# Optimization experiments

Hardware: AMD Instinct MI355X
Metric: run time of the kernel (lower is better)

Reference implementation:

```python
import math
import jax, jax.numpy as jnp
from jax import lax

D_MODEL = 1024
BATCH = 32
SEQ = 256
DEPTH = 4
DEC_BATCH = 8
DEC_SEQ = 4096
PAST_LEN = 256

GRID_W = 64
N_EVEN = (DEPTH + 1) // 2
N_ODD = DEPTH // 2
A_WIDTH = D_MODEL // 2
A_GROUPS = 4
A_CH = A_WIDTH // A_GROUPS
CHUNK = 128
B_WIDTH = D_MODEL // 2
HYENA_ORDER = 2
FILTER_BANDS = 16
FILTER_EMB = 2 * FILTER_BANDS + 1
FILTER_HIDDEN = 64
IN_EVEN = 2 * A_WIDTH + (HYENA_ORDER + 1) * B_WIDTH
MIX_EVEN = A_WIDTH + B_WIDTH
MLA_HEADS = 8
Q_RANK = D_MODEL // 2
KV_RANK = D_MODEL // 4
NOPE_DIM = 128
ROPE_DIM = 64
V_DIM = 128
QK_DIM = NOPE_DIM + ROPE_DIM
ROPE_BASE = 10000.0
Q_BLOCK = 128
D_FF = ((8 * D_MODEL // 3 + 127) // 128) * 128
EPS = 1e-6


def rmsnorm(x, g):
    xf = x.astype(jnp.float32)
    y = xf * lax.rsqrt(jnp.mean(xf * xf, axis=-1, keepdims=True) + EPS)
    return (y * g.astype(jnp.float32)).astype(x.dtype)


def dwconv3(x, w, b):
    xp = jnp.pad(x, ((0, 0), (1, 1), (0, 0)))
    return xp[:, :-2] * w[0] + xp[:, 1:-1] * w[1] + xp[:, 2:] * w[2] + b


def adaln(cond, w, b):
    m = jax.nn.silu(cond) @ w + b
    return jnp.split(m[:, None, :], 6, axis=-1)


def axial_rope(x, seq_len):
    rows = seq_len // GRID_W
    row = jnp.repeat(jnp.arange(rows), GRID_W)
    col = jnp.tile(jnp.arange(GRID_W), rows)
    half = ROPE_DIM // 2
    inv = 1.0 / (ROPE_BASE ** (jnp.arange(0, half, 2, dtype=jnp.float32) / half))

    def rot(xa, pos):
        ang = pos.astype(jnp.float32)[:, None] * inv[None]
        cos = jnp.cos(ang)[None, :, None, :]
        sin = jnp.sin(ang)[None, :, None, :]
        x1, x2 = jnp.split(xa.astype(jnp.float32), 2, axis=-1)
        return jnp.concatenate([x1 * cos - x2 * sin, x2 * cos + x1 * sin], axis=-1)

    xr, xc = jnp.split(x, 2, axis=-1)
    return jnp.concatenate([rot(xr, row), rot(xc, col)], axis=-1).astype(x.dtype)


def rope_heads(x, seq_len):
    return jnp.concatenate([x[..., :NOPE_DIM], axial_rope(x[..., NOPE_DIM:], seq_len)], axis=-1)


def hyena_filters(L, w1, b1, w2, b2, w3, freq, decay):
    f32 = jnp.float32
    t = jnp.arange(L, dtype=f32)
    tn = t / L
    bands = jnp.arange(1, FILTER_BANDS + 1, dtype=f32)
    ang = (2.0 * math.pi) * tn[:, None] * bands[None]
    z = jnp.concatenate([tn[:, None], jnp.sin(ang), jnp.cos(ang)], axis=-1)
    fr = freq.astype(f32)
    h = jnp.sin(fr * (z @ w1.astype(f32) + b1.astype(f32)))
    h = jnp.sin(fr * (h @ w2.astype(f32) + b2.astype(f32)))
    h = (h @ w3.astype(f32)).reshape(L, HYENA_ORDER, B_WIDTH)
    dist = jnp.abs(t - L // 2) / L
    h = h * jnp.exp(-jnp.abs(decay.astype(f32))[None] * dist[:, None, None])
    return h / (jnp.sum(jnp.abs(h), axis=0, keepdims=True) + EPS)


def long_conv(u, h, d):
    L = u.shape[1]
    n = 2 * L
    y = jnp.fft.irfft(jnp.fft.rfft(u, n=n, axis=1) * jnp.fft.rfft(h, n=n, axis=0)[None], n=n, axis=1)
    return y[:, L // 2: L // 2 + L] + u * d.astype(jnp.float32)


def even_mixer(h, P, i):
    B, L, _ = h.shape
    p = h @ P['mix_w_in'][i]
    u, v = jnp.split(jax.nn.gelu(p[..., :2 * A_WIDTH]), 2, axis=-1)
    v = v.reshape(B, L // CHUNK, CHUNK, A_GROUPS, A_CH)
    s = jnp.einsum('gpq,bnqgc->bnpgc', P['sgu_w'][i], v) + P['sgu_b'][i].T[None, None, :, :, None]
    a_out = u * s.reshape(B, L, A_WIDTH)
    xb = dwconv3(p[..., 2 * A_WIDTH:], P['hy_conv_w'][i], P['hy_conv_b'][i]).astype(jnp.float32)
    vb, x1, x2 = jnp.split(xb, 3, axis=-1)
    filt = hyena_filters(L, P['hy_f_w1'][i], P['hy_f_b1'][i], P['hy_f_w2'][i], P['hy_f_b2'][i],
                         P['hy_f_w3'][i], P['hy_f_freq'][i], P['hy_decay'][i])
    d = P['hy_d'][i]
    z = x1 * long_conv(vb, filt[:, 0], d[0])
    z = x2 * long_conv(z, filt[:, 1], d[1])
    return jnp.concatenate([a_out, z.astype(h.dtype)], axis=-1) @ P['mix_w_out'][i]


def mla_queries(h, P, j):
    B, L, _ = h.shape
    q = (rmsnorm(h @ P['mla_w_dq'][j], P['mla_q_norm'][j]) @ P['mla_w_uq'][j]).reshape(B, L, MLA_HEADS, QK_DIM)
    return rmsnorm(q, P['mla_q_head_norm'][j])


def mla_compress(h, P, j):
    dkv = h @ P['mla_w_dkv'][j]
    return rmsnorm(dkv[..., :KV_RANK], P['mla_kv_norm'][j]), dkv[..., KV_RANK:]


def mla_expand(ckv, krope, P, j):
    B, L, _ = ckv.shape
    kv = (ckv @ P['mla_w_ukv'][j]).reshape(B, L, MLA_HEADS, NOPE_DIM + V_DIM)
    k = jnp.concatenate([kv[..., :NOPE_DIM],
                         jnp.broadcast_to(krope[:, :, None, :], (B, L, MLA_HEADS, ROPE_DIM))], axis=-1)
    return rmsnorm(k, P['mla_k_head_norm'][j]), kv[..., NOPE_DIM:]


def block_attention(q, k, v):
    B, Lq, H, Dk = q.shape
    nb = Lq // Q_BLOCK
    scale = 1.0 / math.sqrt(Dk)
    qb = q.reshape(B, nb, Q_BLOCK, H, Dk).transpose(1, 0, 2, 3, 4)

    def one(qblk):
        s = jnp.einsum('bqhd,bkhd->bhqk', qblk, k).astype(jnp.float32) * scale
        pr = jax.nn.softmax(s, axis=-1)
        return jnp.einsum('bhqk,bkhd->bqhd', pr.astype(v.dtype), v)

    out = lax.map(one, qb)
    return out.transpose(1, 0, 2, 3, 4).reshape(B, Lq, H * v.shape[-1])


def conv_ffn(h, P, l):
    up = dwconv3(h @ P['ffn_w_up'][l], P['ffn_conv_w'][l], P['ffn_conv_b'][l])
    g, u = jnp.split(up, 2, axis=-1)
    return (jax.nn.silu(g) * u) @ P['ffn_w_down'][l]


def trunk(x, cond, P, ctx_cache):
    B, L, _ = x.shape
    latent = ctx_cache is not None
    new_ckv = []
    new_kr = []
    for l in range(DEPTH):
        sh1, sc1, g1, sh2, sc2, g2 = adaln(cond, P['ada_w'][l], P['ada_b'][l])
        h = rmsnorm(x, P['norm_g'][l, 0]) * (1.0 + sc1) + sh1
        if l % 2 == 0:
            out = even_mixer(h, P, l // 2)
        else:
            j = l // 2
            q = mla_queries(h, P, j)
            ckv, kr = mla_compress(h, P, j)
            k, v = mla_expand(ckv, kr, P, j)
            if latent:
                q = rope_heads(q, L)
                k = rope_heads(k, L)
                kc, vc = mla_expand(ctx_cache[0][:, j], ctx_cache[1][:, j], P, j)
                k = jnp.concatenate([k, kc], axis=1)
                v = jnp.concatenate([v, vc], axis=1)
            else:
                new_ckv.append(ckv)
                new_kr.append(kr)
            out = block_attention(q, k, v) @ P['mla_w_o'][j]
        x = x + g1 * out
        h = rmsnorm(x, P['norm_g'][l, 1]) * (1.0 + sc2) + sh2
        x = x + g2 * conv_ffn(h, P, l)
    return x, new_ckv, new_kr


def setup_inputs(seed: int = 0) -> dict:
    key = jax.random.key(seed)
    ks = iter(jax.random.split(key, 64))

    def nrm(shape, scale):
        return jax.random.normal(next(ks), shape, jnp.float32) * scale

    def gain(shape):
        return 1.0 + nrm(shape, 0.05)

    D = D_MODEL
    return {
        'x_prompt': nrm((BATCH, SEQ, D), 1.0),
        'x_sample': nrm((DEC_BATCH, DEC_SEQ, D), 1.0),
        'cache_ckv': nrm((DEC_BATCH, N_ODD, PAST_LEN, KV_RANK), 1.0),
        'cache_krope': nrm((DEC_BATCH, N_ODD, PAST_LEN, ROPE_DIM), 1.0),
        'c': nrm((DEC_BATCH, D), 1.0),
        'c_ctx': nrm((D,), 1.0),
        'ada_w': nrm((DEPTH, D, 6 * D), 0.5 * D ** -0.5),
        'ada_b': nrm((DEPTH, 6 * D), 0.02),
        'norm_g': gain((DEPTH, 2, D)),
        'mix_w_in': nrm((N_EVEN, D, IN_EVEN), D ** -0.5),
        'sgu_w': nrm((N_EVEN, A_GROUPS, CHUNK, CHUNK), CHUNK ** -0.5),
        'sgu_b': nrm((N_EVEN, A_GROUPS, CHUNK), 0.02),
        'hy_conv_w': nrm((N_EVEN, 3, (HYENA_ORDER + 1) * B_WIDTH), 3 ** -0.5),
        'hy_conv_b': nrm((N_EVEN, (HYENA_ORDER + 1) * B_WIDTH), 0.02),
        'hy_f_w1': nrm((N_EVEN, FILTER_EMB, FILTER_HIDDEN), FILTER_EMB ** -0.5),
        'hy_f_b1': nrm((N_EVEN, FILTER_HIDDEN), 0.02),
        'hy_f_w2': nrm((N_EVEN, FILTER_HIDDEN, FILTER_HIDDEN), FILTER_HIDDEN ** -0.5),
        'hy_f_b2': nrm((N_EVEN, FILTER_HIDDEN), 0.02),
        'hy_f_w3': nrm((N_EVEN, FILTER_HIDDEN, HYENA_ORDER * B_WIDTH), FILTER_HIDDEN ** -0.5),
        'hy_f_freq': 1.0 + nrm((N_EVEN, FILTER_HIDDEN), 0.1),
        'hy_decay': jax.random.uniform(next(ks), (N_EVEN, HYENA_ORDER, B_WIDTH), jnp.float32, 3.0, 15.0),
        'hy_d': nrm((N_EVEN, HYENA_ORDER, B_WIDTH), 0.1),
        'mix_w_out': nrm((N_EVEN, MIX_EVEN, D), MIX_EVEN ** -0.5),
        'mla_w_dq': nrm((N_ODD, D, Q_RANK), D ** -0.5),
        'mla_q_norm': gain((N_ODD, Q_RANK)),
        'mla_w_uq': nrm((N_ODD, Q_RANK, MLA_HEADS * QK_DIM), Q_RANK ** -0.5),
        'mla_w_dkv': nrm((N_ODD, D, KV_RANK + ROPE_DIM), D ** -0.5),
        'mla_kv_norm': gain((N_ODD, KV_RANK)),
        'mla_w_ukv': nrm((N_ODD, KV_RANK, MLA_HEADS * (NOPE_DIM + V_DIM)), KV_RANK ** -0.5),
        'mla_q_head_norm': gain((N_ODD, QK_DIM)),
        'mla_k_head_norm': gain((N_ODD, QK_DIM)),
        'mla_w_o': nrm((N_ODD, MLA_HEADS * V_DIM, D), (MLA_HEADS * V_DIM) ** -0.5),
        'ffn_w_up': nrm((DEPTH, D, 2 * D_FF), D ** -0.5),
        'ffn_conv_w': nrm((DEPTH, 3, 2 * D_FF), 3 ** -0.5),
        'ffn_conv_b': nrm((DEPTH, 2 * D_FF), 0.02),
        'ffn_w_down': nrm((DEPTH, D_FF, D), D_FF ** -0.5),
    }


def reference(x_prompt, x_sample, cache_ckv, cache_krope, c, c_ctx,
              ada_w, ada_b, norm_g,
              mix_w_in, sgu_w, sgu_b, hy_conv_w, hy_conv_b,
              hy_f_w1, hy_f_b1, hy_f_w2, hy_f_b2, hy_f_w3, hy_f_freq, hy_decay, hy_d, mix_w_out,
              mla_w_dq, mla_q_norm, mla_w_uq, mla_w_dkv, mla_kv_norm, mla_w_ukv,
              mla_q_head_norm, mla_k_head_norm, mla_w_o,
              ffn_w_up, ffn_conv_w, ffn_conv_b, ffn_w_down):
    P = {
        'ada_w': ada_w, 'ada_b': ada_b, 'norm_g': norm_g,
        'mix_w_in': mix_w_in, 'sgu_w': sgu_w, 'sgu_b': sgu_b,
        'hy_conv_w': hy_conv_w, 'hy_conv_b': hy_conv_b,
        'hy_f_w1': hy_f_w1, 'hy_f_b1': hy_f_b1, 'hy_f_w2': hy_f_w2, 'hy_f_b2': hy_f_b2,
        'hy_f_w3': hy_f_w3, 'hy_f_freq': hy_f_freq, 'hy_decay': hy_decay, 'hy_d': hy_d,
        'mix_w_out': mix_w_out,
        'mla_w_dq': mla_w_dq, 'mla_q_norm': mla_q_norm, 'mla_w_uq': mla_w_uq,
        'mla_w_dkv': mla_w_dkv, 'mla_kv_norm': mla_kv_norm, 'mla_w_ukv': mla_w_ukv,
        'mla_q_head_norm': mla_q_head_norm, 'mla_k_head_norm': mla_k_head_norm, 'mla_w_o': mla_w_o,
        'ffn_w_up': ffn_w_up, 'ffn_conv_w': ffn_conv_w, 'ffn_conv_b': ffn_conv_b, 'ffn_w_down': ffn_w_down,
    }
    y_prompt, ckv_list, kr_list = trunk(x_prompt, c_ctx[None, :], P, None)
    new_cache_ckv = jnp.stack(ckv_list, axis=1)
    new_cache_krope = jnp.stack(kr_list, axis=1)
# ... rest of the reference not shown
```

## Files before the change

### kernel.hip

```cpp
#include <hip/hip_runtime.h>
#include <hip/hip_cooperative_groups.h>
#include <cstdio>
namespace cg = cooperative_groups;

typedef unsigned short u16;
using bf16x8 = __attribute__((ext_vector_type(8))) short;
using f32x4 = __attribute__((ext_vector_type(4))) float;
using f32x16 = __attribute__((ext_vector_type(16))) float;
#define DI __device__ __forceinline__

constexpr int T = 40960;
constexpr int TP = 8192;
constexpr int TK = 43008;
constexpr float EPS = 1e-6f;
constexpr size_t LDS_BYTES = 139264;

constexpr size_t OFF_WMIXIN = 0;
constexpr size_t OFF_WMIXOUT = OFF_WMIXIN + (size_t)2 * 2560 * 1024 * 2;
constexpr size_t OFF_WDQKV = OFF_WMIXOUT + (size_t)2 * 1024 * 1024 * 2;
constexpr size_t OFF_WUQ = OFF_WDQKV + (size_t)2 * 1024 * 1024 * 2;
constexpr size_t OFF_WUKV = OFF_WUQ + (size_t)2 * 1536 * 512 * 2;
constexpr size_t OFF_WO = OFF_WUKV + (size_t)2 * 2048 * 256 * 2;
constexpr size_t OFF_WSGU = OFF_WO + (size_t)2 * 1024 * 1024 * 2;
constexpr size_t OFF_WUP = OFF_WSGU + (size_t)2 * 4 * 128 * 128 * 2;
constexpr size_t OFF_WDOWN = OFF_WUP + (size_t)5632 * 1024 * 2;
constexpr size_t OFF_MOD = OFF_WDOWN + (size_t)1024 * 2816 * 2;
constexpr size_t OFF_FILT = OFF_MOD + (size_t)4 * 9 * 6144 * 4;
constexpr size_t OFF_H2 = OFF_FILT + (size_t)2 * 2 * 512 * 4352 * 2;
constexpr size_t OFF_EDGE = OFF_H2 + (size_t)2 * 4352 * 64 * 4;
constexpr size_t OFF_KR = OFF_EDGE + (size_t)640 * 4 * 5632 * 2;
constexpr size_t OFF_A = OFF_KR + (size_t)TK * 64 * 2;
constexpr size_t OFF_B = OFF_A + (size_t)T * 1024 * 2;
constexpr size_t OFF_BAR = OFF_B + (size_t)346030080;
constexpr size_t OFF_ROPE = OFF_BAR + 256;
constexpr size_t WS_NEED = OFF_ROPE + 64 * 16 * 8;
constexpr size_t A_H = 0, A_Z1 = 0, A_Z2 = (size_t)T * 512 * 2, A_QN = 0, A_CKV = (size_t)T * 512 * 2, A_O = 0;
constexpr size_t B_VT = 0, B_PRT = (size_t)T * 512 * 2, B_MIX = B_PRT + (size_t)T * 1536 * 2;
constexpr size_t B_DQKV = 0, B_Q = 0, B_K = (size_t)T * 1536 * 2, B_V = B_K + (size_t)TK * 1536 * 2;
constexpr size_t B_ACT = 0;
constexpr size_t VT_SAMPLE_OFF = (size_t)32 * 8 * 128 * 256;

struct Params {
  const float* in[36];
  float* out;
  char* ws;
};


constexpr int PARM_OFF = 138240;
struct PV {
  char* smem;
  DI unsigned long long ld(int k) const {
    int off = PARM_OFF + 8 * k;
    asm volatile("" : "+v"(off));
    const unsigned long long v = *(const unsigned long long*)(smem + off);
    const unsigned lo = __builtin_amdgcn_readfirstlane((unsigned)v), hi = __builtin_amdgcn_readfirstlane((unsigned)(v >> 32));
    return ((unsigned long long)hi << 32) | lo;
  }
  DI const float* in(int k) const { return (const float*)(const __attribute__((address_space(1))) float*)ld(k); }
  DI float* out() const { return (float*)(__attribute__((address_space(1))) float*)ld(36); }
  DI char* ws() const { return (char*)(__attribute__((address_space(1))) char*)ld(37); }
};

DI int TIDX() { int t = (int)__builtin_amdgcn_workitem_id_x(); asm volatile("" : "+v"(t)); return t; }
DI u16 f2bf(float x) { unsigned u = __float_as_uint(x); u += 0x7fffu + ((u >> 16) & 1u); return (u16)(u >> 16); }
DI float bf2f(u16 h) { return __uint_as_float(((unsigned)h) << 16); }
DI unsigned pack2(float a, float b) { unsigned r; asm("v_cvt_pk_bf16_f32 %0, %1, %2" : "=v"(r) : "v"(a), "v"(b)); return r; }
DI uint2 pack4(float a, float b, float c, float d) { uint2 r; r.x = pack2(a, b); r.y = pack2(c, d); return r; }
DI float lo16(unsigned w) { return __uint_as_float(w << 16); }
DI float hi16(unsigned w) { return __uint_as_float(w & 0xffff0000u); }
DI float gelu_tanh(float x) { const float y = x * (1.f + 0.044715f * x * x); return x * __builtin_amdgcn_rcpf(1.f + __builtin_amdgcn_exp2f(-2.302208198f * y)); }
DI float silu(float x) { return x * __builtin_amdgcn_rcpf(1.f + __builtin_amdgcn_exp2f(-1.4426950409f * x)); }
DI int condrow(int m) { return m < TP ? 0 : 1 + ((m - TP) >> 12); }
template <int MASK> DI float shx(float v, int lane) {
  if (MASK == 32) return __int_as_float(__builtin_amdgcn_ds_bpermute((lane ^ 32) << 2, __float_as_int(v)));
  return __int_as_float(__builtin_amdgcn_ds_swizzle(__float_as_int(v), (MASK << 10) | 0x1f));
}
DI float wave_sum(float v, int lane) {
  v += shx<32>(v, lane); v += shx<16>(v, lane); v += shx<8>(v, lane);
  v += shx<4>(v, lane); v += shx<2>(v, lane); v += shx<1>(v, lane); return v;
}
DI int opaque_i(int x) { asm volatile("" : "+s"(x)); return x; }
DI int first_unit(int base) { const int G = opaque_i((int)gridDim.x); int r = (int)blockIdx.x - (base % G); if (r < 0) r += G; return r; }
DI const float* xin_row(const PV& p, int l, int m) {
  if (l == 0) return m < TP ? p.in(0) + (size_t)m * 1024 : p.in(1) + (size_t)(m - TP) * 1024;
  return p.out() + (size_t)m * 1024;
}


DI void grid_barrier(unsigned* bar, unsigned& bar_no) {
  asm volatile("s_waitcnt vmcnt(0)" ::: "memory");
  __syncthreads();
  ++bar_no;
  if (TIDX() == 0) {
    __builtin_amdgcn_fence(__ATOMIC_RELEASE, "agent");
    asm volatile("s_waitcnt vmcnt(0)" ::: "memory");
    const unsigned target = bar_no * gridDim.x;
    __hip_atomic_fetch_add(bar, 1u, __ATOMIC_RELAXED, __HIP_MEMORY_SCOPE_AGENT);
    while (__hip_atomic_load(bar, __ATOMIC_RELAXED, __HIP_MEMORY_SCOPE_AGENT) < target) __builtin_amdgcn_s_sleep(1);
    __builtin_amdgcn_fence(__ATOMIC_ACQUIRE, "agent");
    asm volatile("s_waitcnt vmcnt(0)" ::: "memory");
  }
  __syncthreads();
}

template <int MODE>
DI int rowmap(int n, int row0) {
  if (MODE == 0) return n + row0;
  return n < 2816 ? (n >> 7) * 256 + (n & 127) : ((n - 2816) >> 7) * 256 + 128 + ((n - 2816) & 127);
}
template <int MODE>
DI void convT(const float* __restrict__ src, u16* __restrict__ dst, int K, int N, int row0, char* smem, int& base) {
  u16* tl = (u16*)smem;
  const int tid = TIDX();
  const int nN = N >> 6, nunits = (K >> 6) * nN;
  for (int u = first_unit(base); u < nunits; u += gridDim.x) {
    const int k0 = (u / nN) << 6, n0 = (u % nN) << 6;
#pragma unroll
    for (int i = 0; i < 2; ++i) {
      const int r = (tid >> 4) + 32 * i, c4 = (tid & 15) * 4;
      const float4 v = *(const float4*)(src + (size_t)(k0 + r) * N + n0 + c4);
      tl[(c4 + 0) * 72 + r] = f2bf(v.x); tl[(c4 + 1) * 72 + r] = f2bf(v.y);
      tl[(c4 + 2) * 72 + r] = f2bf(v.z); tl[(c4 + 3) * 72 + r] = f2bf(v.w);
    }
    __syncthreads();
    {
      const int n = tid >> 3, kc = (tid & 7) * 8;
      const uint4 v = *(const uint4*)(tl + n * 72 + kc);
      *(uint4*)(dst + (size_t)rowmap<MODE>(n0 + n, row0) * K + k0 + kc) = v;
    }
    __syncthreads();
  }
  base += nunits;
}

DI void convert_ffn_weights(const PV& p, int l, char* smem, int& base) {
  convT<1>(p.in(32) + (size_t)l * 1024 * 5632, (u16*)(p.ws() + OFF_WUP), 1024, 5632, 0, smem, base);
  convT<0>(p.in(35) + (size_t)l * 2816 * 1024, (u16*)(p.ws() + OFF_WDOWN), 2816, 1024, 0, smem, base);
}

DI void phase_prep(const PV& p, char* smem) {
  const int tid = TIDX();
  int base = 0;
  char* ws = p.ws();
  for (int i = 0; i < 2; ++i) {
    convT<0>(p.in(9) + (size_t)i * 1024 * 2560, (u16*)(ws + OFF_WMIXIN) + (size_t)i * 2560 * 1024, 1024, 2560, 0, smem, base);
    convT<0>(p.in(22) + (size_t)i * 1024 * 1024, (u16*)(ws + OFF_WMIXOUT) + (size_t)i * 1024 * 1024, 1024, 1024, 0, smem, base);
    convT<0>(p.in(23) + (size_t)i * 1024 * 512, (u16*)(ws + OFF_WDQKV) + (size_t)i * 1024 * 1024, 1024, 512, 0, smem, base);
    convT<0>(p.in(26) + (size_t)i * 1024 * 320, (u16*)(ws + OFF_WDQKV) + (size_t)i * 1024 * 1024, 1024, 320, 512, smem, base);
    convT<0>(p.in(25) + (size_t)i * 512 * 1536, (u16*)(ws + OFF_WUQ) + (size_t)i * 1536 * 512, 512, 1536, 0, smem, base);
    convT<0>(p.in(28) + (size_t)i * 256 * 2048, (u16*)(ws + OFF_WUKV) + (size_t)i * 2048 * 256, 256, 2048, 0, smem, base);
    convT<0>(p.in(31) + (size_t)i * 1024 * 1024, (u16*)(ws + OFF_WO) + (size_t)i * 1024 * 1024, 1024, 1024, 0, smem, base);
  }
  convert_ffn_weights(p, 0, smem, base);
  {
    const long gtid = (long)blockIdx.x * blockDim.x + tid, gsz = (long)gridDim.x * blockDim.x;
    for (long i = gtid; i < 2 * 192 * 1024; i += gsz) {
      const int j = (int)(i / (192 * 1024)), r = (int)(i % (192 * 1024));
      ((u16*)(ws + OFF_WDQKV))[(size_t)j * 1024 * 1024 + (size_t)832 * 1024 + r] = 0;
    }
    for (long i = gtid; i < 2 * 4 * 128 * 128; i += gsz) ((u16*)(ws + OFF_WSGU))[i] = f2bf(p.in(10)[i]);
    for (long i = gtid; i < 64 * 16; i += gsz) {
      const int pos = (int)(i >> 4), f = (int)(i & 15);
      const float inv = exp2f(-(float)f * (13.287712379549449f / 16.f));
      float sn, cs;
      sincosf((float)pos * inv, &sn, &cs);
      ((float2*)(ws + OFF_ROPE))[i] = make_float2(cs, sn);
    }
  }
  {
    float* sc = (float*)smem;
    float* part = sc + 9 * 1024;
    __syncthreads();
    for (int i = tid; i < 9 * 1024; i += 512) {
      const int r = i >> 10, k = i & 1023;
      const float c = r == 0 ? p.in(5)[k] : p.in(4)[(r - 1) * 1024 + k];
      sc[i] = silu(c);
    }
    __syncthreads();
    float* MOD = (float*)(ws + OFF_MOD);
    const int nunits = 4 * 96;
    for (int u = first_unit(base); u < nunits; u += gridDim.x) {
      const int l = u / 96, n0 = (u % 96) * 64;
      const int col = n0 + (tid & 63), kg = tid >> 6;
      float acc[9];
#pragma unroll
      for (int r = 0; r < 9; ++r) acc[r] = 0.f;
      const float* w = p.in(6) + (size_t)l * 1024 * 6144 + col;
#pragma unroll 4
      for (int k = kg * 128; k < kg * 128 + 128; ++k) {
        const float wv = w[(size_t)k * 6144];
#pragma unroll
        for (int r = 0; r < 9; ++r) acc[r] += sc[r * 1024 + k] * wv;
      }
#pragma unroll
      for (int r = 0; r < 9; ++r) part[(kg * 9 + r) * 64 + (tid & 63)] = acc[r];
      __syncthreads();
      for (int i = tid; i < 576; i += 512) {
        const int r = i >> 6, cc = i & 63;
        float s = p.in(7)[l * 6144 + n0 + cc];
#pragma unroll
        for (int g = 0; g < 8; ++g) s += part[(g * 9 + r) * 64 + cc];
        MOD[(size_t)(l * 9 + r) * 6144 + n0 + cc] = s;
      }
      __syncthreads();
    }
    base += nunits;
  }
  {
    float* zf = (float*)smem;
    float* h1 = zf + 8 * 36;
    float* H2 = (float*)(ws + OFF_H2);
    const int nunits = 2 * 544;
    for (int u = first_unit(base); u < nunits; u += gridDim.x) {
      const int i = u / 544, tg0 = (u % 544) * 8;
      __syncthreads();
      if (tid < 8 * 33) {
        const int tt = tid / 33, e = tid % 33;
        const int tg = tg0 + tt;
        const float L = tg < 256 ? 256.f : 4096.f;
        const float t = tg < 256 ? (float)tg : (float)(tg - 256);
        const float tn = t / L;
        float v;
        if (e == 0) v = tn;
        else if (e <= 16) v = sinf((6.283185307179586f * tn) * (float)e);
        else v = cosf((6.283185307179586f * tn) * (float)(e - 16));
        zf[tt * 36 + e] = v;
      }
      __syncthreads();
      const int tt = tid >> 6, jj = tid & 63;
      const float fr = p.in(19)[i * 64 + jj];
      {
        float a = p.in(15)[i * 64 + jj];
        const float* w1 = p.in(14) + (size_t)i * 33 * 64 + jj;
        for (int e = 0; e < 33; ++e) a += zf[tt * 36 + e] * w1[e * 64];
        h1[tt * 64 + jj] = sinf(fr * a);
      }
      __syncthreads();
      {
        float a = p.in(17)[i * 64 + jj];
        const float* w2 = p.in(16) + (size_t)i * 64 * 64 + jj;
        for (int e = 0; e < 64; ++e) a += h1[tt * 64 + e] * w2[e * 64];
        H2[((size_t)i * 4352 + tg0 + tt) * 64 + jj] = sinf(fr * a);
      }
    }
    base += nunits;
    __syncthreads();
  }
}

DI void phase_filters(const PV& p, char* smem) {
  const int tid = TIDX();
  float* w3s = (float*)smem;
  float* red = w3s + 512;
  float* nrm = red + 512;
  float* hbuf = nrm + 8;
  const float* H2 = (const float*)(p.ws() + OFF_H2);
  u16* FILT = (u16*)(p.ws() + OFF_FILT);
  for (int u = blockIdx.x; u < 512; u += gridDim.x) {
    const int kind = (u >> 7) & 1, i = u >> 8, cg8 = (u & 127) * 8;
    const int L = kind ? 4096 : 256, tbase = kind ? 256 : 0;
    __syncthreads();
    { const int j = tid >> 3, cc = tid & 7; w3s[j * 8 + cc] = p.in(18)[((size_t)i * 64 + j) * 1024 + cg8 + cc]; }
    __syncthreads();
    const int cc = tid & 7, tq = tid >> 3;
    const int col = cg8 + cc, o = col >> 9, c = col & 511;
    const float dec = fabsf(p.in(20)[(i * 2 + o) * 512 + c]);
    float asum = 0.f;
    for (int t = tq; t < L; t += 64) {
      const float4* hr = (const float4*)(H2 + ((size_t)i * 4352 + tbase + t) * 64);
      float a = 0.f;
#pragma unroll
      for (int j4 = 0; j4 < 16; ++j4) {
        const float4 hv = hr[j4];
        a += hv.x * w3s[(j4 * 4 + 0) * 8 + cc]; a += hv.y * w3s[(j4 * 4 + 1) * 8 + cc];
        a += hv.z * w3s[(j4 * 4 + 2) * 8 + cc]; a += hv.w * w3s[(j4 * 4 + 3) * 8 + cc];
      }
      const float dist = fabsf((float)(t - L / 2)) / (float)L;
      a *= expf(-dec * dist);
      hbuf[cc * L + t] = a;
      asum += fabsf(a);
    }
    red[tid] = asum;
    __syncthreads();
    if (tid < 8) { float s = 0.f; for (int q = 0; q < 64; ++q) s += red[q * 8 + tid]; nrm[tid] = 1.f / (s + EPS); }
    __syncthreads();
    for (int idx = tid; idx < 8 * L; idx += 512) {
      const int c2 = idx / L, t = idx - c2 * L;
      const int col2 = cg8 + c2, o2 = col2 >> 9, cch = col2 & 511;
      FILT[((size_t)(i * 2 + o2) * 512 + cch) * 4352 + tbase + t] = f2bf(hbuf[c2 * L + t] * nrm[c2]);
    }
  }
  __syncthreads();
}

DI void phase_norm(const PV& p, int l, int part, int lx) {
  const int tid_ = TIDX(); const int lane = tid_ & 63, wid = tid_ >> 6;
  const float* MOD = (const float*)(p.ws() + OFF_MOD);
  const float* g = p.in(8) + (size_t)(l * 2 + part) * 1024;
  u16* H = (u16*)(p.ws() + OFF_A + A_H);
  const int stride = gridDim.x * 8;
  for (int row0 = blockIdx.x * 8 + wid; row0 < T; row0 += 2 * stride) {
    float4 v[2][4];
#pragma unroll
    for (int w = 0; w < 2; ++w) {
      const int row = row0 + w * stride;
      if (row < T) {
        const float* xr = xin_row(p, lx, row);
#pragma unroll
        for (int i = 0; i < 4; ++i) v[w][i] = *(const float4*)(xr + (i * 64 + lane) * 4);
      }
    }
#pragma unroll
    for (int w = 0; w < 2; ++w) {
      const int row = row0 + w * stride;
      if (row < T) {
        float ss = 0.f;
#pragma unroll
        for (int i = 0; i < 4; ++i) ss += v[w][i].x * v[w][i].x + v[w][i].y * v[w][i].y + v[w][i].z * v[w][i].z + v[w][i].w * v[w][i].w;
        ss = wave_sum(ss, lane);
        const float r = rsqrtf(ss * (1.f / 1024.f) + EPS);
        const float* mr = MOD + (size_t)(l * 9 + condrow(row)) * 6144 + part * 3072;
#pragma unroll
        for (int i = 0; i < 4; ++i) {
          const int k = (i * 64 + lane) * 4;
          const float4 gv = *(const float4*)(g + k), sh = *(const float4*)(mr + k), sc = *(const float4*)(mr + 1024 + k);
          const float a = v[w][i].x * r * gv.x * (1.f + sc.x) + sh.x;
          const float b = v[w][i].y * r * gv.y * (1.f + sc.y) + sh.y;
          const float c = v[w][i].z * r * gv.z * (1.f + sc.z) + sh.z;
          const float d = v[w][i].w * r * gv.w * (1.f + sc.w) + sh.w;
          *(uint2*)(H + (size_t)row * 1024 + k) = pack4(a, b, c, d);
        }
      }
    }
  }
}

template <bool SWAP, class Epi, class Pre>
DI void gemm_tile(const u16* A, int lda, const u16* Bt, int ldb, int K, int m0, int n0, char* smem, Epi epi, Pre pre) {
  const int tid = TIDX(), lane = tid & 63, wid = tid >> 6;
  const int wm = wid >> 1, wn = wid & 1, fr = lane & 15, fq = lane >> 4;
  const int lrow = tid >> 3, kc = tid & 7;
  const u16* ga = A + (size_t)(m0 + lrow) * lda + kc * 8;
  const u16* gb = Bt + (size_t)(n0 + lrow) * ldb + kc * 8;
  const int soff = lrow * 128 + ((kc ^ (lrow & 7)) << 4);
  uint4 ra[4], rb[2];
  f32x4 acc[4][4];
#pragma unroll
  for (int i = 0; i < 4; ++i)
#pragma unroll
    for (int j = 0; j < 4; ++j) acc[i][j] = f32x4{0.f, 0.f, 0.f, 0.f};
  const int nk = K >> 6;
#pragma unroll
  for (int i = 0; i < 4; ++i) ra[i] = *(const uint4*)(ga + (size_t)(64 * i) * lda);
#pragma unroll
  for (int i = 0; i < 2; ++i) rb[i] = *(const uint4*)(gb + (size_t)(64 * i) * ldb);
#pragma unroll
  for (int i = 0; i < 4; ++i) *(uint4*)(smem + soff + i * 8192) = ra[i];
#pragma unroll
  for (int i = 0; i < 2; ++i) *(uint4*)(smem + 32768 + soff + i * 8192) = rb[i];
  __syncthreads();
  for (int kt = 0; kt < nk; ++kt) {
    const bool more = kt + 1 < nk;
    if (more) {
      const int k0 = (kt + 1) << 6;
#pragma unroll
      for (int i = 0; i < 4; ++i) ra[i] = *(const uint4*)(ga + (size_t)(64 * i) * lda + k0);
#pragma unroll
      for (int i = 0; i < 2; ++i) rb[i] = *(const uint4*)(gb + (size_t)(64 * i) * ldb + k0);
    }
    const char* sa = smem + (kt & 1) * 49152;
    const char* sb = sa + 32768;
#pragma unroll
    for (int ks = 0; ks < 2; ++ks) {
      bf16x8 af[4], bfv[4];
      const int co = ((ks * 4 + fq) ^ (fr & 7)) << 4;
#pragma unroll
      for (int mi = 0; mi < 4; ++mi) af[mi] = *(const bf16x8*)(sa + (wm * 64 + mi * 16 + fr) * 128 + co);
#pragma unroll
      for (int ni = 0; ni < 4; ++ni) bfv[ni] = *(const bf16x8*)(sb + (wn * 64 + ni * 16 + fr) * 128 + co);
#pragma unroll
      for (int mi = 0; mi < 4; ++mi)
#pragma unroll
        for (int ni = 0; ni < 4; ++ni)
          acc[mi][ni] = SWAP ? __builtin_amdgcn_mfma_f32_16x16x32_bf16(bfv[ni], af[mi], acc[mi][ni], 0, 0, 0)
                             : __builtin_amdgcn_mfma_f32_16x16x32_bf16(af[mi], bfv[ni], acc[mi][ni], 0, 0, 0);
    }
    if (more) {
      char* da = smem + ((kt + 1) & 1) * 49152;
#pragma unroll
      for (int i = 0; i < 4; ++i) *(uint4*)(da + soff + i * 8192) = ra[i];
#pragma unroll
      for (int i = 0; i < 2; ++i) *(uint4*)(da + 32768 + soff + i * 8192) = rb[i];
    }
    __syncthreads();
  }
  uint2 pv[4][4];
#pragma unroll
  for (int mi = 0; mi < 4; ++mi)
#pragma unroll
    for (int ni = 0; ni < 4; ++ni) {
      if (SWAP) pv[mi][ni] = pre(m0 + wm * 64 + mi * 16 + fr, n0 + wn * 64 + ni * 16 + fq * 4);
      else pv[mi][ni] = pre(m0 + wm * 64 + mi * 16 + fq * 4, n0 + wn * 64 + ni * 16 + fr);
    }
// ... 555 lines not shown
          raw[w][k] = *(const uint4*)src;
        }
      }
    }
#pragma unroll
    for (int w = 0; w < 2; ++w) {
      const int u = u0 + w * stride;
      if (u < T + TK) {
        const bool isq = u < T;
        const int t = isq ? u : u - T;
        const float* hn = isq ? qhn : khn;
        float v[3][8];
#pragma unroll
        for (int k = 0; k < 3; ++k) {
          const uint4 a = raw[w][k];
          v[k][0] = lo16(a.x); v[k][1] = hi16(a.x); v[k][2] = lo16(a.y); v[k][3] = hi16(a.y);
          v[k][4] = lo16(a.z); v[k][5] = hi16(a.z); v[k][6] = lo16(a.w); v[k][7] = hi16(a.w);
        }
        float ss = 0.f;
#pragma unroll
        for (int k = 0; k < 3; ++k)
#pragma unroll
          for (int e = 0; e < 8; ++e) ss += v[k][e] * v[k][e];
        ss += shx<1>(ss, lane); ss += shx<2>(ss, lane); ss += shx<4>(ss, lane);
        const float r = rsqrtf(ss * (1.f / 192.f) + EPS);
#pragma unroll
        for (int k = 0; k < 3; ++k) {
          const float4 g0 = *(const float4*)(hn + 8 * (l8 + 8 * k)), g1 = *(const float4*)(hn + 8 * (l8 + 8 * k) + 4);
          v[k][0] *= r * g0.x; v[k][1] *= r * g0.y; v[k][2] *= r * g0.z; v[k][3] *= r * g0.w;
          v[k][4] *= r * g1.x; v[k][5] *= r * g1.y; v[k][6] *= r * g1.z; v[k][7] *= r * g1.w;
        }
        if (t >= TP && t < T) {
          const int tl = (t - TP) & 4095;
          const int pos = l8 < 4 ? (tl >> 6) : (tl & 63);
          const float4* rp = (const float4*)(ROPE + pos * 16 + (l8 & 1) * 8);
          const float4 c01 = rp[0], c23 = rp[1], c45 = rp[2], c67 = rp[3];
          const float cs[8] = {c01.x, c01.z, c23.x, c23.z, c45.x, c45.z, c67.x, c67.z};
          const float sn[8] = {c01.y, c01.w, c23.y, c23.w, c45.y, c45.w, c67.y, c67.w};
#pragma unroll
          for (int e = 0; e < 8; ++e) {
            const float x = v[2][e];
            const float partner = shx<2>(x, lane);
            v[2][e] = (l8 & 2) ? x * cs[e] + partner * sn[e] : x * cs[e] - partner * sn[e];
          }
        }
        const float sc = isq ? QSCALE : 1.f;
#pragma unroll
        for (int k = 0; k < 3; ++k) {
          uint4 o;
          o.x = pack2(v[k][0] * sc, v[k][1] * sc); o.y = pack2(v[k][2] * sc, v[k][3] * sc);
          o.z = pack2(v[k][4] * sc, v[k][5] * sc); o.w = pack2(v[k][6] * sc, v[k][7] * sc);
          *(uint4*)(basep[w] + 8 * (l8 + 8 * k)) = o;
        }
      }
    }
  }
}

DI void attn_item(const PV& p, int kind, int seq, int h, int q0, char* smem) {
  const int tid = TIDX(), lane = tid & 63, wid = tid >> 6;
  const int il = lane & 31, hh = lane >> 5;
  const u16* Q = (const u16*)(p.ws() + OFF_B + B_Q);
  const u16* Kb = (const u16*)(p.ws() + OFF_B + B_K);
  const u16* Vt = (const u16*)(p.ws() + OFF_B + B_V);
  u16* O = (u16*)(p.ws() + OFF_A + A_O);
  const int Lk = kind ? 4352 : 256, nkt = Lk >> 6;
  const u16* vbase = Vt + (kind ? VT_SAMPLE_OFF + (size_t)(seq * 8 + h) * 128 * 4352 : (size_t)(seq * 8 + h) * 128 * 256);
  const int tq = q0 + wid * 32 + il;
  bf16x8 qf[12];
#pragma unroll
  for (int ks = 0; ks < 12; ++ks) qf[ks] = *(const bf16x8*)(Q + ((size_t)tq * 8 + h) * 192 + 16 * ks + 8 * hh);
  f32x16 oacc[4];
#pragma unroll
  for (int a = 0; a < 4; ++a)
#pragma unroll
    for (int r = 0; r < 16; ++r) oacc[a][r] = 0.f;
  float mrun = -INFINITY, lrun = 0.f;
  const int sw = (il >> 1) & 7;
  int ko[4], vob[4];
#pragma unroll
  for (int a = 0; a < 4; ++a) ko[a] = il * 384 + (((2 * a + hh) ^ sw) << 4);
#pragma unroll
  for (int c = 0; c < 4; ++c) vob[c] = il * 128 + (((2 * c + hh) ^ sw) << 4);
  LAS unsigned char* lds = (LAS unsigned char*)smem;
  unsigned kso[3], vso[2];
#pragma unroll
  for (int i = 0; i < 3; ++i) {
    const int id = tid + 512 * i, r = id / 24, pc = id - r * 24;
    const int ch = (pc & ~7) | ((pc & 7) ^ ((r >> 1) & 7));
    kso[i] = (unsigned)(r * 3072 + ch * 16);
  }
#pragma unroll
  for (int i = 0; i < 2; ++i) {
    const int id = tid + 512 * i, dd = id >> 3, pc = id & 7;
    const int ch = pc ^ ((dd >> 1) & 7);
    vso[i] = (unsigned)(dd * Lk * 2 + ch * 16);
  }
  const unsigned ldst = (unsigned)(tid >> 6) * 1024u;
#define ATT_STAGE(kt_, s_)                                                                                      \
  {                                                                                                            \
    const int k0_ = (kt_) * 64;                                                                                \
    const int rowbase_ = kind ? (k0_ < 4096 ? TP + seq * 4096 + k0_ : T + seq * 256 + (k0_ - 4096)) : seq * 256 + k0_; \
    const char* kg_ = (const char*)(Kb + ((size_t)rowbase_ * 8 + h) * 192);                                     \
    const char* vg_ = (const char*)(vbase + k0_);                                                              \
    _Pragma("unroll") for (int i_ = 0; i_ < 3; ++i_)                                                           \
      __builtin_amdgcn_global_load_lds((const unsigned*)(kg_ + kso[i_]), (LAS unsigned*)(lds + (s_) * 40960 + ldst + i_ * 8192), 16, 0, 0); \
    _Pragma("unroll") for (int i_ = 0; i_ < 2; ++i_)                                                           \
      __builtin_amdgcn_global_load_lds((const unsigned*)(vg_ + vso[i_]), (LAS unsigned*)(lds + (s_) * 40960 + 24576 + ldst + i_ * 8192), 16, 0, 0); \
  }
  __syncthreads();
  ATT_STAGE(0, 0)
  asm volatile("s_waitcnt vmcnt(0)" ::: "memory");
  __syncthreads();
  for (int kt = 0; kt < nkt; ++kt) {
    const bool more = kt + 1 < nkt;
    if (more) ATT_STAGE(kt + 1, (kt + 1) & 1)
    const char* Ks = smem + (kt & 1) * 40960;
    const char* Vs = Ks + 24576;
    f32x16 s2[2];
    __builtin_amdgcn_s_setprio(1);
#pragma unroll
    for (int st = 0; st < 2; ++st) {
#pragma unroll
      for (int r = 0; r < 16; ++r) s2[st][r] = 0.f;
#pragma unroll
      for (int ks = 0; ks < 12; ++ks) {
        const bf16x8 kf = *(const bf16x8*)(Ks + ko[ks & 3] + st * 12288 + (ks >> 2) * 128);
        s2[st] = __builtin_amdgcn_mfma_f32_32x32x16_bf16(kf, qf[ks], s2[st], 0, 0, 0);
      }
    }
    __builtin_amdgcn_s_setprio(0);
    {
      float pmax = s2[0][0];
#pragma unroll
      for (int r = 1; r < 16; ++r) pmax = fmaxf(pmax, s2[0][r]);
#pragma unroll
      for (int r = 0; r < 16; ++r) pmax = fmaxf(pmax, s2[1][r]);
      { auto rr = __builtin_amdgcn_permlane32_swap(__float_as_uint(pmax), __float_as_uint(pmax), false, false);
        pmax = fmaxf(__uint_as_float(rr[0]), __uint_as_float(rr[1])); }
      if (!__all(pmax - mrun <= 11.541560327f)) {
        const float mn = fmaxf(mrun, pmax);
        const float alpha = __builtin_amdgcn_exp2f(mrun - mn);
        mrun = mn;
        lrun *= alpha;
#pragma unroll
        for (int a = 0; a < 4; ++a)
#pragma unroll
          for (int r = 0; r < 16; ++r) oacc[a][r] *= alpha;
      }
      float psum = 0.f;
#pragma unroll
      for (int st = 0; st < 2; ++st)
#pragma unroll
        for (int r = 0; r < 16; ++r) { const float pv = __builtin_amdgcn_exp2f(s2[st][r] - mrun); s2[st][r] = pv; psum += pv; }
      lrun += psum;
    }
    __builtin_amdgcn_s_setprio(1);
#pragma unroll
    for (int st = 0; st < 2; ++st)
#pragma unroll
      for (int sb = 0; sb < 2; ++sb) {
        union { bf16x8 v; unsigned w[4]; } pb;
#pragma unroll
        for (int w = 0; w < 4; ++w) pb.w[w] = pack2(s2[st][8 * sb + 2 * w], s2[st][8 * sb + 2 * w + 1]);
#pragma unroll
        for (int dt = 0; dt < 4; ++dt) {
          const bf16x8 vf = *(const bf16x8*)(Vs + vob[2 * st + sb] + dt * 4096);
          oacc[dt] = __builtin_amdgcn_mfma_f32_32x32x16_bf16(vf, pb.v, oacc[dt], 0, 0, 0);
        }
      }
    __builtin_amdgcn_s_setprio(0);
    asm volatile("s_waitcnt vmcnt(0)" ::: "memory");
    __syncthreads();
  }
#undef ATT_STAGE
  float ltot;
  { auto rr = __builtin_amdgcn_permlane32_swap(__float_as_uint(lrun), __float_as_uint(lrun), false, false); ltot = __uint_as_float(rr[0]) + __uint_as_float(rr[1]); }
  const float inv = 1.f / ltot;
#pragma unroll
  for (int dt = 0; dt < 4; ++dt)
#pragma unroll
    for (int g = 0; g < 4; ++g) {
      const int d = dt * 32 + 8 * g + 4 * hh;
      *(uint2*)(O + (size_t)tq * 1024 + h * 128 + d) =
          pack4(oacc[dt][4 * g] * inv, oacc[dt][4 * g + 1] * inv, oacc[dt][4 * g + 2] * inv, oacc[dt][4 * g + 3] * inv);
    }
}
DI void phase_attention(const PV& p, char* smem) {
  const bool xmap = gridDim.x == 256;
  const int Gq = opaque_i((int)gridDim.x);
  const int nit = xmap ? 5 : (1280 + Gq - 1) / Gq;
#pragma unroll 1
  for (int r = 0; r < nit; ++r) {
    int kind, seq, h, q0;
    if (xmap) {
      if (r < 4) {
        const int xcd = blockIdx.x & 7, slot = blockIdx.x >> 3;
        const int pair = xcd + 8 * (2 * r + (slot >> 4)), qb = slot & 15;
        kind = 1; seq = pair >> 3; h = pair & 7; q0 = TP + seq * 4096 + qb * 256;
      } else {
        kind = 0; seq = blockIdx.x >> 3; h = blockIdx.x & 7; q0 = seq * 256;
      }
    } else {
      const int it = blockIdx.x + r * gridDim.x;
      if (it >= 1280) break;
      if (it < 1024) { const int pair = it >> 4, qb = it & 15; kind = 1; seq = pair >> 3; h = pair & 7; q0 = TP + seq * 4096 + qb * 256; }
      else { const int i2 = it - 1024; kind = 0; seq = i2 >> 3; h = i2 & 7; q0 = seq * 256; }
    }
    attn_item(p, kind, seq, h, q0, smem);
  }
  __syncthreads();
}

DI size_t act_blk(int t, int a) { return (size_t)(t >> 8) * (256 * 2816) + (size_t)(a >> 6) * (256 * 64) + (size_t)((t & 255) * 64 + (a & 63)); }
DI float dpp_ror1(float x) { return __int_as_float(__builtin_amdgcn_update_dpp(0, __float_as_int(x), 0x121, 0xf, 0xf, false)); }
DI float dpp_ror15(float x) { return __int_as_float(__builtin_amdgcn_update_dpp(0, __float_as_int(x), 0x12F, 0xf, 0xf, false)); }
struct EpiFFN {
  u16* ACT; u16* EDGE; const float* cw; const float* cb;
  DI void operator()(const f32x4 (&acc)[2][2][4][2], int pm, int pn, int wr, int wc, int fr, int fq) const {
#pragma unroll
    for (int n = 0; n < 2; ++n) {
      const int a = pn * 128 + wc * 32 + n * 16 + fq * 4;
      const float4 w0g = *(const float4*)(cw + a), w1g = *(const float4*)(cw + 5632 + a), w2g = *(const float4*)(cw + 11264 + a), bg = *(const float4*)(cb + a);
      const float4 w0u = *(const float4*)(cw + 2816 + a), w1u = *(const float4*)(cw + 5632 + 2816 + a), w2u = *(const float4*)(cw + 11264 + 2816 + a), bu = *(const float4*)(cb + 2816 + a);
#pragma unroll
      for (int ai = 0; ai < 2; ++ai) {
        const int rbase = pm * 256 + ai * 128 + wr * 64;
        const size_t erow = (size_t)(rbase >> 6) * 4;
#pragma unroll
        for (int m = 0; m < 4; ++m) {
          const int mp = m > 0 ? m - 1 : 0, mn = m < 3 ? m + 1 : 3;
          float o[4];
#define FFN_ONE(J, C)                                                                                         \
          {                                                                                                   \
            const float g = acc[ai][0][m][n][J], u = acc[ai][1][m][n][J];                                     \
            const float gpv = m > 0 ? acc[ai][0][mp][n][J] : 0.f, gnx = m < 3 ? acc[ai][0][mn][n][J] : 0.f;   \
            const float upv = m > 0 ? acc[ai][1][mp][n][J] : 0.f, unx = m < 3 ? acc[ai][1][mn][n][J] : 0.f;   \
            const float gp = dpp_ror1(fr == 15 ? gpv : g), gn = dpp_ror15(fr == 0 ? gnx : g);                \
            const float up = dpp_ror1(fr == 15 ? upv : u), un = dpp_ror15(fr == 0 ? unx : u);                \
            const float cg = w0g.C * gp + w1g.C * g + w2g.C * gn + bg.C;                                      \
            const float cu = w0u.C * up + w1u.C * u + w2u.C * un + bu.C;                                      \
            o[J] = silu(cg) * cu;                                                                             \
          }
          FFN_ONE(0, x) FFN_ONE(1, y) FFN_ONE(2, z) FFN_ONE(3, w)
#undef FFN_ONE
          *(uint2*)(ACT + act_blk(rbase + m * 16 + fr, a)) = pack4(o[0], o[1], o[2], o[3]);
          if ((m == 0 && fr < 2) || (m == 3 && fr >= 14)) {
            const int ri = m == 0 ? fr : fr - 12;
            u16* e = EDGE + (erow + ri) * 5632 + pn * 256 + wc * 32 + n * 16 + fq * 4;
            *(uint2*)e = pack4(acc[ai][0][m][n][0], acc[ai][0][m][n][1], acc[ai][0][m][n][2], acc[ai][0][m][n][3]);
            *(uint2*)(e + 128) = pack4(acc[ai][1][m][n][0], acc[ai][1][m][n][1], acc[ai][1][m][n][2], acc[ai][1][m][n][3]);
          }
        }
      }
    }
  }
};
DI void phase_ffn_up(const PV& p, int l, char* smem) {
  EpiFFN E;
  E.ACT = (u16*)(p.ws() + OFF_B + B_ACT); E.EDGE = (u16*)(p.ws() + OFF_EDGE);
  E.cw = p.in(33) + (size_t)l * 3 * 5632; E.cb = p.in(34) + (size_t)l * 5632;
  TileSched<160, 22, 16, 8, 4, 16, 2> S; S.init();
  gemm8(smem, (const u16*)(p.ws() + OFF_A + A_H), (const u16*)(p.ws() + OFF_WUP), 1024, S, E);
}
DI void phase_ffn_fix(const PV& p, int l) {
  const u16* EDGE = (const u16*)(p.ws() + OFF_EDGE);
  u16* ACT = (u16*)(p.ws() + OFF_B + B_ACT);
  const float* cw = p.in(33) + (size_t)l * 3 * 5632;
  const float* cb = p.in(34) + (size_t)l * 5632;
  const long gtid = (long)blockIdx.x * blockDim.x + TIDX(), gsz = (long)gridDim.x * blockDim.x;
  for (long idx = gtid; idx < (long)640 * 2 * 2816; idx += gsz) {
    const int a = (int)(idx % 2816), rr = (int)(idx / 2816), which = rr & 1, sidx = rr >> 1;
    const int t = sidx * 64 + (which ? 63 : 0);
    const int tb = which ? t + 1 : t;
    const bool seqb = tb < TP ? (tb & 255) == 0 : ((tb - TP) & 4095) == 0;
    if (seqb) continue;
    const int pc = (a >> 7) * 256 + (a & 127);
    const u16 *pr, *cu, *nx;
    if (which == 0) { pr = EDGE + ((size_t)(sidx - 1) * 4 + 3) * 5632; cu = EDGE + ((size_t)sidx * 4 + 0) * 5632; nx = EDGE + ((size_t)sidx * 4 + 1) * 5632; }
    else { pr = EDGE + ((size_t)sidx * 4 + 2) * 5632; cu = EDGE + ((size_t)sidx * 4 + 3) * 5632; nx = EDGE + ((size_t)(sidx + 1) * 4 + 0) * 5632; }
    const float g = cw[a] * bf2f(pr[pc]) + cw[5632 + a] * bf2f(cu[pc]) + cw[11264 + a] * bf2f(nx[pc]) + cb[a];
    const float uu = cw[2816 + a] * bf2f(pr[pc + 128]) + cw[5632 + 2816 + a] * bf2f(cu[pc + 128]) + cw[11264 + 2816 + a] * bf2f(nx[pc + 128]) + cb[2816 + a];
    ACT[act_blk(t, a)] = f2bf(silu(g) * uu);
  }
}

#ifndef PH
#define RUN(k, ...) __VA_ARGS__
#else
#define RUN(k, ...) if (PH == k) { __VA_ARGS__ }
#endif
extern "C" __global__ void __launch_bounds__(512) fwd_megakernel(Params kp) {
  extern __shared__ __attribute__((aligned(16))) char smem[];
  cg::grid_group grid = cg::this_grid();
  if (TIDX() == 0) {
    unsigned long long* t = (unsigned long long*)(smem + PARM_OFF);
#pragma unroll
    for (int k = 0; k < 36; ++k) t[k] = (unsigned long long)kp.in[k];
    t[36] = (unsigned long long)kp.out; t[37] = (unsigned long long)kp.ws;
  }
  __syncthreads();
  PV p; p.smem = smem;
  unsigned* bar = (unsigned*)(p.ws() + OFF_BAR);
  unsigned bar_no = 0;
  RUN(0, phase_prep(p, smem);)
  grid.sync();
  RUN(1, phase_filters(p, smem);)
  for (int l = 0; l < 4; ++l) {
    const int i = l >> 1;
    RUN(2, phase_norm(p, l, 0, l);)
    RUN(0, if (l > 0) { int base = 0; convert_ffn_weights(p, l, smem, base); })
    grid_barrier(bar, bar_no);
    if ((l & 1) == 0) {
      RUN(3, phase_mix_in(p, i, smem);)
      grid_barrier(bar, bar_no);
      RUN(4, phase_sgu(p, i, smem);)
      RUN(5, phase_conv(p, i, 0, smem);)
      grid_barrier(bar, bar_no);
      RUN(5, phase_conv(p, i, 1, smem);)
      grid_barrier(bar, bar_no);
      RUN(6, phase_ztrans(p, smem);)
      grid_barrier(bar, bar_no);
      RUN(7, phase_resid_gemm(p, l, l, (const u16*)(p.ws() + OFF_B + B_MIX), 1024, (const u16*)(p.ws() + OFF_WMIXOUT) + (size_t)i * 1024 * 1024, 2048, smem);)
      grid_barrier(bar, bar_no);
    } else {
      RUN(8, phase_dqkv(p, i, smem);)
      grid_barrier(bar, bar_no);
      RUN(9, phase_mla_norms(p, i);)
      grid_barrier(bar, bar_no);
      RUN(10, phase_uq_ukv(p, i, smem);)
      grid_barrier(bar, bar_no);
      RUN(11, phase_finalize(p, i);)
      grid_barrier(bar, bar_no);
      RUN(12, phase_attention(p, smem);)
      grid_barrier(bar, bar_no);
      RUN(7, phase_resid_gemm(p, l, l, (const u16*)(p.ws() + OFF_A + A_O), 1024, (const u16*)(p.ws() + OFF_WO) + (size_t)i * 1024 * 1024, 2048, smem);)
      grid_barrier(bar, bar_no);
    }
    RUN(2, phase_norm(p, l, 1, 1);)
    grid_barrier(bar, bar_no);
    RUN(13, phase_ffn_up(p, l, smem);)
    grid_barrier(bar, bar_no);
    RUN(14, phase_ffn_fix(p, l);)
    grid_barrier(bar, bar_no);
    RUN(7, phase_resid_gemm(p, l, 1, (const u16*)(p.ws() + OFF_B + B_ACT), 2816, (const u16*)(p.ws() + OFF_WDOWN), 5120, smem);)
    grid_barrier(bar, bar_no);
  }
}

extern "C" void kernel_launch(void* const* d_in, const int* in_sizes, int n_in,
                              void* d_out, int out_size, void* d_ws, size_t ws_size,
                              hipStream_t stream) {
  static int grid_blocks = 0;
  if (!grid_blocks) {
    int dev = 0, cus = 0, per_cu = 0;
    (void)hipGetDevice(&dev);
    (void)hipDeviceGetAttribute(&cus, hipDeviceAttributeMultiprocessorCount, dev);
    (void)hipFuncSetAttribute((const void*)fwd_megakernel, hipFuncAttributeMaxDynamicSharedMemorySize, (int)LDS_BYTES);
    (void)hipOccupancyMaxActiveBlocksPerMultiprocessor(&per_cu, fwd_megakernel, 512, LDS_BYTES);
    if (per_cu < 1) per_cu = 1;
    if (per_cu > 1) per_cu = 1;
    grid_blocks = cus * per_cu;
  }
  if (ws_size < WS_NEED) fprintf(stderr, "workspace too small: %zu < %zu\n", ws_size, (size_t)WS_NEED);
  Params p{};
  for (int i = 0; i < 36; ++i) p.in[i] = (const float*)d_in[i];
  p.out = (float*)d_out;
  p.ws = (char*)d_ws;
  (void)hipMemsetAsync((char*)d_ws + OFF_BAR, 0, 256, stream);
  void* args[] = {&p};
  hipError_t e = hipLaunchCooperativeKernel((void*)fwd_megakernel, dim3(grid_blocks), dim3(512), args, LDS_BYTES, stream);
  if (e != hipSuccess) fprintf(stderr, "cooperative launch failed: %s (grid %d)\n", hipGetErrorString(e), grid_blocks);
}
```

Before: 8.733 ms.

## Replace flat grid barrier with hierarchical per-XCD two-level barrier

Replaces the single global atomic counter grid barrier with a two-level barrier: blocks first arrive on a per-XCD counter (XCC id read from a hardware register), and only the last arriver per XCD touches a top-level counter and generation flag. Per-XCD block counts are discovered once at startup and cached in LDS. The intent is to cut contention and cross-die atomic traffic on the many grid-wide syncs inside the megakernel. It adds spin timeouts and extra workspace for the counters, and depends on the XCC register layout being correct.

```diff
diff --git a/kernel.hip b/kernel.hip
--- a/kernel.hip
+++ b/kernel.hip
@@ -32,7 +32,7 @@
 constexpr size_t OFF_A = OFF_KR + (size_t)TK * 64 * 2;
 constexpr size_t OFF_B = OFF_A + (size_t)T * 1024 * 2;
 constexpr size_t OFF_BAR = OFF_B + (size_t)346030080;
-constexpr size_t OFF_ROPE = OFF_BAR + 256;
+constexpr size_t OFF_ROPE = OFF_BAR + 16384;
 constexpr size_t WS_NEED = OFF_ROPE + 64 * 16 * 8;
 constexpr size_t A_H = 0, A_Z1 = 0, A_Z2 = (size_t)T * 512 * 2, A_QN = 0, A_CKV = (size_t)T * 512 * 2, A_O = 0;
 constexpr size_t B_VT = 0, B_PRT = (size_t)T * 512 * 2, B_MIX = B_PRT + (size_t)T * 1536 * 2;
@@ -88,18 +88,63 @@
 }
 
 
-DI void grid_barrier(unsigned* bar, unsigned& bar_no) {
+#define XB_TMO      128
+#define XB_XCNT(j)  (256  + 64 * (j))
+#define XB_XSUB(j)  (1280 + 64 * (j))
+#define XB_XGEN(j)  (2304 + 64 * (j))
+#define XB_TOP      3328
+#define XB_TOPGEN   3392
+#define XB_SPIN_CAP (1u << 22)
+#define LASB __attribute__((address_space(3)))
+DI unsigned xb_ld(unsigned* p) { return __hip_atomic_load(p, __ATOMIC_RELAXED, __HIP_MEMORY_SCOPE_AGENT); }
+DI unsigned xb_add(unsigned* p, unsigned v) { return __hip_atomic_fetch_add(p, v, __ATOMIC_RELAXED, __HIP_MEMORY_SCOPE_AGENT); }
+DI unsigned xb_xcc_id() { return (unsigned)__builtin_amdgcn_s_getreg((3 << 11) | 20) & 0xFu; }
+#define XB_SPIN(cond, bar) do { unsigned _sp = 0; while (cond) { __builtin_amdgcn_s_sleep(1); \
+    if ((++_sp & 255u) == 0u) { if (xb_ld(&(bar)[XB_TMO])) break; if (_sp > XB_SPIN_CAP) { atomicAdd(&(bar)[XB_TMO], 1u); break; } } } } while (0)
+struct XcdBarrier { unsigned* bar; unsigned x; volatile LASB unsigned* st; };
+DI XcdBarrier xcd_barrier_post(unsigned* bar, volatile LASB unsigned* st) {
+  XcdBarrier b; b.bar = bar; b.x = xb_xcc_id(); b.st = st;
+  if (TIDX() == 0) (void)xb_add(&bar[XB_XCNT(b.x)], 1u);
+  return b;
+}
+DI void xcd_barrier_complete(unsigned* bar, unsigned x, unsigned& nloc, unsigned& nx) {
+  const unsigned G = gridDim.x;
+  unsigned sum, cnt, mine, sp = 0u;
+  for (;;) {
+    sum = 0u; cnt = 0u; mine = 0u;
+#pragma unroll
+    for (unsigned j = 0; j < 16; ++j) { const unsigned c = xb_ld(&bar[XB_XCNT(j)]); sum += c; cnt += (c > 0u) ? 1u : 0u; mine = (j == x) ? c : mine; }
+    if (sum == G) break;
+    __builtin_amdgcn_s_sleep(1);
+    if ((++sp & 255u) == 0u) { if (xb_ld(&bar[XB_TMO])) break; if (sp > XB_SPIN_CAP) { atomicAdd(&bar[XB_TMO], 1u); break; } }
+  }
+  nloc = mine > 0u ? mine : 1u; nx = cnt > 0u ? cnt : 1u;
+}
+DI void xcd_barrier(const XcdBarrier& b) {
   asm volatile("s_waitcnt vmcnt(0)" ::: "memory");
   __syncthreads();
-  ++bar_no;
   if (TIDX() == 0) {
-    __builtin_amdgcn_fence(__ATOMIC_RELEASE, "agent");
-    asm volatile("s_waitcnt vmcnt(0)" ::: "memory");
-    const unsigned target = bar_no * gridDim.x;
-    __hip_atomic_fetch_add(bar, 1u, __ATOMIC_RELAXED, __HIP_MEMORY_SCOPE_AGENT);
-    while (__hip_atomic_load(bar, __ATOMIC_RELAXED, __HIP_MEMORY_SCOPE_AGENT) < target) __builtin_amdgcn_s_sleep(1);
-    __builtin_amdgcn_fence(__ATOMIC_ACQUIRE, "agent");
-    asm volatile("s_waitcnt vmcnt(0)" ::: "memory");
+    unsigned* bar = b.bar;
+    __builtin_amdgcn_s_waitcnt(0);
+    unsigned nloc = b.st[0], nx = b.st[1];
+    if (nloc == 0u) { xcd_barrier_complete(bar, b.x, nloc, nx); b.st[0] = nloc; b.st[1] = nx; }
+    const unsigned old = xb_add(&bar[XB_XSUB(b.x)], 1u);
+    const unsigned gen = old / nloc;
+    if (old + 1u == (gen + 1u) * nloc) {
+      __builtin_amdgcn_fence(__ATOMIC_RELEASE, "agent");
+      asm volatile("s_waitcnt vmcnt(0)" ::: "memory");
+      const unsigned og = xb_add(&bar[XB_TOP], 1u);
+      const unsigned tg = og / nx;
+      if (og + 1u == (tg + 1u) * nx) xb_add(&bar[XB_TOPGEN], 1u);
+      else XB_SPIN(xb_ld(&bar[XB_TOPGEN]) == tg, bar);
+      __builtin_amdgcn_fence(__ATOMIC_ACQUIRE, "agent");
+      xb_add(&bar[XB_XGEN(b.x)], 1u);
+      asm volatile("s_waitcnt vmcnt(0)" ::: "memory");
+    } else {
+      XB_SPIN(xb_ld(&bar[XB_XGEN(b.x)]) == gen, bar);
+      __builtin_amdgcn_fence(__ATOMIC_ACQUIRE, "agent");
+      asm volatile("s_waitcnt vmcnt(0)" ::: "memory");
+    }
   }
   __syncthreads();
 }
@@ -1261,7 +1306,9 @@
   __syncthreads();
   PV p; p.smem = smem;
   unsigned* bar = (unsigned*)(p.ws() + OFF_BAR);
-  unsigned bar_no = 0;
+  if (TIDX() == 0) { *(unsigned*)(smem + PARM_OFF + 512) = 0u; *(unsigned*)(smem + PARM_OFF + 516) = 0u; }
+  __syncthreads();
+  const XcdBarrier xb = xcd_barrier_post(bar, (volatile LASB unsigned*)(smem + PARM_OFF + 512));
   RUN(0, phase_prep(p, smem);)
   grid.sync();
   RUN(1, phase_filters(p, smem);)
@@ -1269,41 +1316,41 @@
     const int i = l >> 1;
     RUN(2, phase_norm(p, l, 0, l);)
     RUN(0, if (l > 0) { int base = 0; convert_ffn_weights(p, l, smem, base); })
-    grid_barrier(bar, bar_no);
+    xcd_barrier(xb);
     if ((l & 1) == 0) {
       RUN(3, phase_mix_in(p, i, smem);)
-      grid_barrier(bar, bar_no);
+      xcd_barrier(xb);
       RUN(4, phase_sgu(p, i, smem);)
       RUN(5, phase_conv(p, i, 0, smem);)
-      grid_barrier(bar, bar_no);
+      xcd_barrier(xb);
       RUN(5, phase_conv(p, i, 1, smem);)
-      grid_barrier(bar, bar_no);
+      xcd_barrier(xb);
       RUN(6, phase_ztrans(p, smem);)
-      grid_barrier(bar, bar_no);
+      xcd_barrier(xb);
       RUN(7, phase_resid_gemm(p, l, l, (const u16*)(p.ws() + OFF_B + B_MIX), 1024, (const u16*)(p.ws() + OFF_WMIXOUT) + (size_t)i * 1024 * 1024, 2048, smem);)
-      grid_barrier(bar, bar_no);
+      xcd_barrier(xb);
     } else {
       RUN(8, phase_dqkv(p, i, smem);)
-      grid_barrier(bar, bar_no);
+      xcd_barrier(xb);
       RUN(9, phase_mla_norms(p, i);)
-      grid_barrier(bar, bar_no);
+      xcd_barrier(xb);
       RUN(10, phase_uq_ukv(p, i, smem);)
-      grid_barrier(bar, bar_no);
+      xcd_barrier(xb);
       RUN(11, phase_finalize(p, i);)
-      grid_barrier(bar, bar_no);
+      xcd_barrier(xb);
       RUN(12, phase_attention(p, smem);)
-      grid_barrier(bar, bar_no);
+      xcd_barrier(xb);
       RUN(7, phase_resid_gemm(p, l, l, (const u16*)(p.ws() + OFF_A + A_O), 1024, (const u16*)(p.ws() + OFF_WO) + (size_t)i * 1024 * 1024, 2048, smem);)
-      grid_barrier(bar, bar_no);
+      xcd_barrier(xb);
     }
     RUN(2, phase_norm(p, l, 1, 1);)
-    grid_barrier(bar, bar_no);
+    xcd_barrier(xb);
     RUN(13, phase_ffn_up(p, l, smem);)
-    grid_barrier(bar, bar_no);
+    xcd_barrier(xb);
     RUN(14, phase_ffn_fix(p, l);)
-    grid_barrier(bar, bar_no);
+    xcd_barrier(xb);
     RUN(7, phase_resid_gemm(p, l, 1, (const u16*)(p.ws() + OFF_B + B_ACT), 2816, (const u16*)(p.ws() + OFF_WDOWN), 5120, smem);)
-    grid_barrier(bar, bar_no);
+    xcd_barrier(xb);
   }
 }
 
@@ -1326,7 +1373,7 @@
   for (int i = 0; i < 36; ++i) p.in[i] = (const float*)d_in[i];
   p.out = (float*)d_out;
   p.ws = (char*)d_ws;
-  (void)hipMemsetAsync((char*)d_ws + OFF_BAR, 0, 256, stream);
+  (void)hipMemsetAsync((char*)d_ws + OFF_BAR, 0, 16384, stream);
   void* args[] = {&p};
   hipError_t e = hipLaunchCooperativeKernel((void*)fwd_megakernel, dim3(grid_blocks), dim3(512), args, LDS_BYTES, stream);
   if (e != hipSuccess) fprintf(stderr, "cooperative launch failed: %s (grid %d)\n", hipGetErrorString(e), grid_blocks);
```

Result: faster. 8.396 ms (-3.9%).
